# Kernel tuning notes

Measured on AMD Instinct MI355X. Metric: run time of the kernel, lower is better.

## Reference

```python
import math
import jax, jax.numpy as jnp
from jax import lax


D_MODEL = 1024
BATCH = 4
SEQ = 8192
DEPTH = 4

N_MIXERS = 3
MEM_LEN = 256
EPS = 1e-6

A_HEADS = 4
A_DQK = D_MODEL // 8
A_DV = D_MODEL // A_HEADS
A_CHUNK = 64
A_CONV = 4
A_IN = 2 * A_HEADS * A_DQK + 2 * A_HEADS * A_DV + 2 * A_HEADS

B_HEADS = 4
B_DK = D_MODEL // 8
B_DV = D_MODEL // B_HEADS
B_RANK = 16
B_TAU = 16.0
B_CHUNK = 32
B_IN = 2 * B_HEADS * B_DK + 2 * B_HEADS * B_DV + B_RANK

C_GROUP = 16
C_GROUPS = D_MODEL // C_GROUP
C_STATE = 64
DT_MIN = 1e-3
DT_MAX = 1e-1

X_HEADS = 4
X_DH = D_MODEL // X_HEADS

D_FF = ((8 * D_MODEL + 3 * 256 - 1) // (3 * 256)) * 256


F32 = jnp.float32


def rmsnorm(x, g):
    xf = x.astype(F32)
    xf = xf * lax.rsqrt(jnp.mean(xf * xf, axis=-1, keepdims=True) + EPS)
    return (xf * g.astype(F32)).astype(x.dtype)


def head_rmsnorm(h, g):
    h = h * lax.rsqrt(jnp.mean(h * h, axis=-1, keepdims=True) + EPS)
    return h.reshape(h.shape[0], h.shape[1], -1) * g.astype(F32)


def causal_dwconv(x, w):
    K = w.shape[0]
    S = x.shape[1]
    xp = jnp.pad(x, ((0, 0), (K - 1, 0), (0, 0)))
    y = xp[:, 0:S] * w[0]
    for j in range(1, K):
        y = y + xp[:, j:j + S] * w[j]
    return y


def to_chunks(t, L):
    Bsz, S, H, d = t.shape
    return t.reshape(Bsz, S // L, L, H, d).transpose(1, 0, 3, 2, 4)


def from_chunks(t):
    nc, Bsz, H, L, d = t.shape
    return t.transpose(1, 0, 3, 2, 4).reshape(Bsz, nc * L, H, d)


def mlstm_mix(xn, w_in, conv_w, gate_b, norm_g, w_out):
    Bsz, S, _ = xn.shape
    H, dk, dv, L = A_HEADS, A_DQK, A_DV, A_CHUNK
    nc = S // L
    proj = xn @ w_in
    qk, v, o, g = jnp.split(proj, [2 * H * dk, 2 * H * dk + H * dv, 2 * H * dk + 2 * H * dv], axis=-1)
    qk = jax.nn.silu(causal_dwconv(qk, conv_w)).astype(F32)
    q = qk[..., :H * dk].reshape(Bsz, S, H, dk) * (dk ** -0.5)
    k = qk[..., H * dk:].reshape(Bsz, S, H, dk)
    v = v.astype(F32).reshape(Bsz, S, H, dv)
    g = g.astype(F32) + gate_b.astype(F32)
    i_pre = g[..., :H]
    log_f = jax.nn.log_sigmoid(g[..., H:])
    gate_chunks = lambda t: t.reshape(Bsz, nc, L, H).transpose(1, 0, 3, 2)
    causal = jnp.tril(jnp.ones((L, L), dtype=bool))

    def step(carry, inp):
        C, n, m = carry
        qc, kc, vc, ic, fc = inp
        b = jnp.cumsum(fc, axis=-1)
        dmat = b[..., :, None] - b[..., None, :] + ic[..., None, :]
        dmat = jnp.where(causal, dmat, -jnp.inf)
        inter = b + m[..., None]
        m_t = jnp.maximum(inter, jnp.max(dmat, axis=-1))
        w_intra = jnp.exp(dmat - m_t[..., None])
        w_inter = jnp.exp(inter - m_t)
        s = jnp.einsum('bhtd,bhsd->bhts', qc, kc) * w_intra
        num = jnp.einsum('bhts,bhsv->bhtv', s, vc) + w_inter[..., None] * jnp.einsum('bhtd,bhdv->bhtv', qc, C)
        den = jnp.sum(s, axis=-1) + w_inter * jnp.einsum('bhtd,bhd->bht', qc, n)
        h = num / jnp.maximum(jnp.abs(den), jnp.exp(-m_t))[..., None]
        g_tot = b[..., -1]
        a = g_tot[..., None] - b + ic
        m_new = jnp.maximum(g_tot + m, jnp.max(a, axis=-1))
        decay = jnp.exp(g_tot + m - m_new)
        wa = jnp.exp(a - m_new[..., None])
        C_new = decay[..., None, None] * C + jnp.einsum('bhs,bhsd,bhsv->bhdv', wa, kc, vc)
        n_new = decay[..., None] * n + jnp.einsum('bhs,bhsd->bhd', wa, kc)
        return (C_new, n_new, m_new), h

    init = (jnp.zeros((Bsz, H, dk, dv), F32), jnp.zeros((Bsz, H, dk), F32), jnp.zeros((Bsz, H), F32))
    _, h = lax.scan(step, init, (to_chunks(q, L), to_chunks(k, L), to_chunks(v, L),
                                 gate_chunks(i_pre), gate_chunks(log_f)))
    h = head_rmsnorm(from_chunks(h), norm_g) * jax.nn.sigmoid(o.astype(F32))
    return h.astype(xn.dtype) @ w_out


def gla_mix(xn, w_in, gate_w2, gate_b, norm_g, w_out):
    Bsz, S, _ = xn.shape
    H, dk, dv, L = B_HEADS, B_DK, B_DV, B_CHUNK
    proj = xn @ w_in
    q, k, v, r, g_low = jnp.split(proj, [H * dk, 2 * H * dk, 2 * H * dk + H * dv, 2 * H * dk + 2 * H * dv], axis=-1)
    log_a = jax.nn.log_sigmoid((g_low @ gate_w2 + gate_b).astype(F32)) / B_TAU
    q = q.astype(F32).reshape(Bsz, S, H, dk) * (dk ** -0.5)
    k = k.astype(F32).reshape(Bsz, S, H, dk)
    v = v.astype(F32).reshape(Bsz, S, H, dv)
    log_a = log_a.reshape(Bsz, S, H, dk)
    causal = jnp.tril(jnp.ones((L, L), dtype=bool))

    def step(state, inp):
        qc, kc, vc, lac = inp
        b = jnp.cumsum(lac, axis=2)
        rel = b[:, :, :, None, :] - b[:, :, None, :, :]
        rel = jnp.where(causal[:, :, None], rel, -jnp.inf)
        s = jnp.einsum('bhtd,bhsd,bhtsd->bhts', qc, kc, jnp.exp(rel))
        o = jnp.einsum('bhts,bhsv->bhtv', s, vc) + jnp.einsum('bhtd,bhdv->bhtv', qc * jnp.exp(b), state)
        b_last = b[:, :, -1:, :]
        k_dec = kc * jnp.exp(b_last - b)
        state = jnp.exp(b_last[:, :, 0, :])[..., None] * state + jnp.einsum('bhsd,bhsv->bhdv', k_dec, vc)
        return state, o

    _, o = lax.scan(step, jnp.zeros((Bsz, H, dk, dv), F32),
                    (to_chunks(q, L), to_chunks(k, L), to_chunks(v, L), to_chunks(log_a, L)))
    o = head_rmsnorm(from_chunks(o), norm_g) * jax.nn.silu(r.astype(F32))
    return o.astype(xn.dtype) @ w_out


def complex_affine_combine(e1, e2):
    ar1, ai1, br1, bi1 = e1
    ar2, ai2, br2, bi2 = e2
    ar = ar1 * ar2 - ai1 * ai2
    ai = ar1 * ai2 + ai1 * ar2
    br = ar2 * br1 - ai2 * bi1 + br2
    bi = ar2 * bi1 + ai2 * br1 + bi2
    return ar, ai, br, bi


def s5_mix(xn, w_in, lam_re, lam_im, log_dt, b_re, b_im, c_re, c_im, d_skip, w_gate, b_gate, w_out):
    Bsz, S, _ = xn.shape
    G, P, Hg = C_GROUPS, C_STATE, C_GROUP
    u = (xn @ w_in).astype(F32).reshape(Bsz, S, G, Hg)
    lr = lam_re.astype(F32)
    li = lam_im.astype(F32)
    dt = jnp.exp(log_dt.astype(F32))[:, None]
    mag = jnp.exp(lr * dt)
    ab_re = mag * jnp.cos(li * dt)
    ab_im = mag * jnp.sin(li * dt)
    den = lr * lr + li * li
    z_re = ((ab_re - 1.0) * lr + ab_im * li) / den
    z_im = (ab_im * lr - (ab_re - 1.0) * li) / den
    br = b_re.astype(F32)
    bi = b_im.astype(F32)
    bb_re = z_re[..., None] * br - z_im[..., None] * bi
    bb_im = z_re[..., None] * bi + z_im[..., None] * br
    bu_re = jnp.einsum('bsgh,gph->bsgp', u, bb_re)
    bu_im = jnp.einsum('bsgh,gph->bsgp', u, bb_im)
    a_re = jnp.broadcast_to(ab_re, (1, S, G, P))
    a_im = jnp.broadcast_to(ab_im, (1, S, G, P))
    _, _, s_re, s_im = lax.associative_scan(complex_affine_combine, (a_re, a_im, bu_re, bu_im), axis=1)
    y = (jnp.einsum('bsgp,ghp->bsgh', s_re, c_re.astype(F32))
         - jnp.einsum('bsgp,ghp->bsgh', s_im, c_im.astype(F32)))
    y = y + d_skip.astype(F32).reshape(G, Hg) * u
    y = jax.nn.gelu(y.reshape(Bsz, S, G * Hg)).astype(xn.dtype)
    y = y * jax.nn.sigmoid(y @ w_gate + b_gate)
    return y @ w_out


def cross_attn(xn, memn, w_q, w_kv, w_o):
    Bsz, S, D = xn.shape
    M = memn.shape[1]
    q = (xn @ w_q).reshape(Bsz, S, X_HEADS, X_DH)
    k, v = jnp.split(memn @ w_kv, 2, axis=-1)
    k = k.reshape(Bsz, M, X_HEADS, X_DH)
    v = v.reshape(Bsz, M, X_HEADS, X_DH)
    s = jnp.einsum('bshd,bmhd->bhsm', q, k).astype(F32) * (X_DH ** -0.5)
    p = jax.nn.softmax(s, axis=-1).astype(v.dtype)
    o = jnp.einsum('bhsm,bmhd->bshd', p, v).reshape(Bsz, S, D)
    return o @ w_o


def swiglu(xn, w_gate, w_up, w_down):
    return (jax.nn.silu(xn @ w_gate) * (xn @ w_up)) @ w_down


def setup_inputs(seed: int = 0) -> dict:
    key = jax.random.key(seed)
    ks = iter(jax.random.split(key, 64))

    def nrm(shape, scale):
        return jax.random.normal(next(ks), shape, F32) * scale

    def gain(shape):
        return 1.0 + nrm(shape, 0.02)

    D = D_MODEL
    n_a = len(range(0, DEPTH, N_MIXERS))
    n_b = len(range(1, DEPTH, N_MIXERS))
    n_c = len(range(2, DEPTH, N_MIXERS))
    d = {}
    d['x'] = nrm((BATCH, SEQ, D), 1.0)
    d['mem'] = nrm((BATCH, MEM_LEN, D), 1.0)
    d['norm_mix'] = gain((DEPTH, D))
    d['norm_x'] = gain((DEPTH, D))
    d['norm_ffn'] = gain((DEPTH, D))
    d['norm_mem'] = gain((D,))
    d['norm_final'] = gain((D,))
    d['a_w_in'] = nrm((n_a, D, A_IN), D ** -0.5)
    d['a_conv_w'] = nrm((n_a, A_CONV, 2 * A_HEADS * A_DQK), A_CONV ** -0.5)
    i_bias = nrm((n_a, A_HEADS), 0.1)
    f_bias = jnp.linspace(3.0, 6.0, A_HEADS, dtype=F32)[None, :] + nrm((n_a, A_HEADS), 0.1)
    d['a_gate_b'] = jnp.concatenate([i_bias, f_bias], axis=-1)
    d['a_norm'] = gain((n_a, A_HEADS * A_DV))
    d['a_w_out'] = nrm((n_a, A_HEADS * A_DV, D), (A_HEADS * A_DV) ** -0.5)
    d['b_w_in'] = nrm((n_b, D, B_IN), D ** -0.5)
    d['b_gate_w2'] = nrm((n_b, B_RANK, B_HEADS * B_DK), B_RANK ** -0.5)
    d['b_gate_b'] = nrm((n_b, B_HEADS * B_DK), 0.1)
    d['b_norm'] = gain((n_b, B_HEADS * B_DV))
    d['b_w_out'] = nrm((n_b, B_HEADS * B_DV, D), (B_HEADS * B_DV) ** -0.5)
    d['c_w_in'] = nrm((n_c, D, D), D ** -0.5)
    d['c_lam_re'] = -0.5 + nrm((n_c, C_GROUPS, C_STATE), 0.01)
    d['c_lam_im'] = math.pi * jnp.arange(C_STATE, dtype=F32)[None, None, :] + nrm((n_c, C_GROUPS, C_STATE), 0.01)
    d['c_log_dt'] = jax.random.uniform(next(ks), (n_c, C_GROUPS), F32, math.log(DT_MIN), math.log(DT_MAX))
    d['c_b_re'] = nrm((n_c, C_GROUPS, C_STATE, C_GROUP), (2 * C_GROUP) ** -0.5)
    d['c_b_im'] = nrm((n_c, C_GROUPS, C_STATE, C_GROUP), (2 * C_GROUP) ** -0.5)
    d['c_c_re'] = nrm((n_c, C_GROUPS, C_GROUP, C_STATE), 0.25)
    d['c_c_im'] = nrm((n_c, C_GROUPS, C_GROUP, C_STATE), 0.25)
    d['c_d'] = nrm((n_c, D), 0.5)
    d['c_w_gate'] = nrm((n_c, D, D), D ** -0.5)
    d['c_b_gate'] = nrm((n_c, D), 0.02)
    d['c_w_out'] = nrm((n_c, D, D), D ** -0.5)
    d['x_w_q'] = nrm((DEPTH, D, D), D ** -0.5)
    d['x_w_kv'] = nrm((DEPTH, D, 2 * D), D ** -0.5)
    d['x_w_o'] = nrm((DEPTH, D, D), D ** -0.5)
    d['f_w_gate'] = nrm((DEPTH, D, D_FF), D ** -0.5)
    d['f_w_up'] = nrm((DEPTH, D, D_FF), D ** -0.5)
    d['f_w_down'] = nrm((DEPTH, D_FF, D), D_FF ** -0.5)
    return d


def reference(x, mem, norm_mix, norm_x, norm_ffn, norm_mem, norm_final,
              a_w_in, a_conv_w, a_gate_b, a_norm, a_w_out,
              b_w_in, b_gate_w2, b_gate_b, b_norm, b_w_out,
              c_w_in, c_lam_re, c_lam_im, c_log_dt, c_b_re, c_b_im, c_c_re, c_c_im,
              c_d, c_w_gate, c_b_gate, c_w_out,
              x_w_q, x_w_kv, x_w_o,
# ... rest of the reference not shown
```

## Files before the change

### kernel.hip

```cpp
#include <hip/hip_runtime.h>
#include <hip/hip_cooperative_groups.h>
#include <cstdio>
namespace cg = cooperative_groups;

typedef unsigned short u16;
typedef short bf16x8 __attribute__((ext_vector_type(8))) __attribute__((may_alias));
typedef short bf16x4 __attribute__((ext_vector_type(4))) __attribute__((may_alias));
typedef float f32x4 __attribute__((ext_vector_type(4))) __attribute__((may_alias));
typedef unsigned u32x4 __attribute__((ext_vector_type(4))) __attribute__((may_alias));
typedef unsigned u32x2 __attribute__((ext_vector_type(2))) __attribute__((may_alias));
#define LAS __attribute__((address_space(3)))
#define DEVI __device__ __forceinline__

constexpr int T_TOK = 32768, DM = 1024, SEQ = 8192;
constexpr int LDS_MAIN = 155648;
constexpr int LDS_BYTES = LDS_MAIN + 16;
constexpr int CH = 128;
constexpr int NCH = SEQ / CH;
constexpr int LP = 136;

constexpr size_t MiB = 1ull << 20;
constexpr size_t SZ_AIN = 3328ull * 1024 * 2, SZ_SQ = 1024ull * 1024 * 2, SZ_FGU = 5632ull * 1024 * 2, SZ_FD = 1024ull * 2816 * 2;
constexpr size_t OFF_W_AIN = 0;
constexpr size_t OFF_W_AOUT = OFF_W_AIN + 2 * SZ_AIN;
// ... 318 lines not shown
        for (int i = 0; i < 4; ++i) { v[i] = *(const f32x4*)(s + i * 256 + lane * 4); ss += v[i][0] * v[i][0] + v[i][1] * v[i][1] + v[i][2] * v[i][2] + v[i][3] * v[i][3]; }
#pragma unroll
        for (int o = 32; o > 0; o >>= 1) ss += __shfl_xor(ss, o);
        const float rs = rsqrtf(ss * (1.f / DM) + 1e-6f);
#pragma unroll
        for (int i = 0; i < 4; ++i) *(u32x2*)(dst + (size_t)r * DM + i * 256 + lane * 4) = pk4(v[i] * rs * gv[i]);
    }
}
DEVI void prep_phase(const float* src, u16* dst, float* ssq) {
    const int lane = otid() & 63, gw = obid() * 8 + (otid() >> 6), nw = gridDim.x * 8;
    for (int r = gw; r < T_TOK; r += nw) {
        const float* s = src + (size_t)r * DM; f32x4 v[4]; float ss = 0.f;
#pragma unroll
        for (int i = 0; i < 4; ++i) { v[i] = *(const f32x4*)(s + i * 256 + lane * 4); ss += v[i][0] * v[i][0] + v[i][1] * v[i][1] + v[i][2] * v[i][2] + v[i][3] * v[i][3]; }
#pragma unroll
        for (int o = 32; o > 0; o >>= 1) ss += __shfl_xor(ss, o);
#pragma unroll
        for (int i = 0; i < 4; ++i) *(u32x2*)(dst + (size_t)r * DM + i * 256 + lane * 4) = pk4(v[i]);
        if (lane == 0) *(f32x4*)(ssq + (size_t)r * 4) = (f32x4){ss, 0.f, 0.f, 0.f};
    }
}
DEVI void rms_final(float* io, const float* g) {
    const int lane = otid() & 63, gw = obid() * 8 + (otid() >> 6), nw = gridDim.x * 8;
    f32x4 gv[4];
#pragma unroll
    for (int i = 0; i < 4; ++i) gv[i] = *(const f32x4*)(g + i * 256 + lane * 4);
    for (int r = gw; r < T_TOK; r += nw) {
        float* s = io + (size_t)r * DM; f32x4 v[4]; float ss = 0.f;
#pragma unroll
        for (int i = 0; i < 4; ++i) { v[i] = *(const f32x4*)(s + i * 256 + lane * 4); ss += v[i][0] * v[i][0] + v[i][1] * v[i][1] + v[i][2] * v[i][2] + v[i][3] * v[i][3]; }
#pragma unroll
        for (int o = 32; o > 0; o >>= 1) ss += __shfl_xor(ss, o);
        const float rs = rsqrtf(ss * (1.f / DM) + 1e-6f);
#pragma unroll
        for (int i = 0; i < 4; ++i) *(f32x4*)(s + i * 256 + lane * 4) = v[i] * rs * gv[i];
    }
}

constexpr int KVP = 264;
DEVI void attn_stage(u16* img, const u16* src, int rstride, int tid) {
#pragma unroll
    for (int it = 0; it < 2; ++it) { u32x4 v[8];
#pragma unroll
        for (int k = 0; k < 8; ++k) { const int i = tid + (it * 8 + k) * 512, r = i >> 5, c8 = (i & 31) * 8; v[k] = *(const u32x4*)(src + (size_t)r * rstride + c8); }
#pragma unroll
        for (int k = 0; k < 8; ++k) { const int i = tid + (it * 8 + k) * 512, r = i >> 5, c8 = (i & 31) * 8; *(u32x4*)(img + r * KVP + c8) = v[k]; } }
}
DEVI void attn_phase(unsigned char* smem, const u16* Q, const u16* Kb, const u16* Vt, u16* O) {
    const int tid = otid(), wid = tid >> 6, lane = tid & 63, fr = lane & 15, fq = lane >> 4;
    u16* img = (u16*)smem;
    for (int item = obid(); item < 1024; item += gridDim.x) {
        const int qb = item & 63, bh = item >> 6, h = bh & 3, b = bh >> 2;
        lds_barrier();
        attn_stage(img, Kb + (size_t)(b * 256) * DM + h * 256, DM, tid);
        lds_barrier();
        bf16x8 pb[1][8]; float inv[1];
#pragma unroll
        for (int rb = 0; rb < 1; ++rb) {
            const size_t qrow = (size_t)b * SEQ + qb * 128 + rb * 128 + wid * 16 + fr;
            const u16* q = Q + qrow * DM + h * 256 + fq * 8;
            bf16x8 qf[8];
#pragma unroll
            for (int ks = 0; ks < 8; ++ks) qf[ks] = *(const bf16x8*)(q + ks * 32);
            f32x4 s[16];
#pragma unroll
            for (int kt = 0; kt < 16; ++kt) { s[kt] = (f32x4){0.f, 0.f, 0.f, 0.f};
#pragma unroll
                for (int ks = 0; ks < 8; ++ks) { const bf16x8 a = *(const bf16x8*)(img + (kt * 16 + fr) * KVP + ks * 32 + fq * 8); s[kt] = mfma16(a, qf[ks], s[kt]); } }
            float mx = -3.0e38f;
#pragma unroll
            for (int kt = 0; kt < 16; ++kt)
#pragma unroll
                for (int j = 0; j < 4; ++j) mx = fmaxf(mx, s[kt][j]);
            mx = fmaxf(mx, __shfl_xor(mx, 16)); mx = fmaxf(mx, __shfl_xor(mx, 32));
            const float sc = 0.0625f * 1.4426950408889634f; float sum = 0.f;
#pragma unroll
            for (int kt = 0; kt < 16; ++kt)
#pragma unroll
                for (int j = 0; j < 4; ++j) { const float e = __builtin_amdgcn_exp2f((s[kt][j] - mx) * sc); s[kt][j] = e; sum += e; }
            sum += __shfl_xor(sum, 16); sum += __shfl_xor(sum, 32);
            inv[rb] = 1.f / sum;
#pragma unroll
            for (int ks = 0; ks < 8; ++ks) { u32x4 w; w.x = cvt_pk(s[2 * ks][0], s[2 * ks][1]); w.y = cvt_pk(s[2 * ks][2], s[2 * ks][3]); w.z = cvt_pk(s[2 * ks + 1][0], s[2 * ks + 1][1]); w.w = cvt_pk(s[2 * ks + 1][2], s[2 * ks + 1][3]);
                pb[rb][ks] = __builtin_bit_cast(bf16x8, w); }
        }
        lds_barrier();
        attn_stage(img, Vt + (size_t)(b * 4 + h) * 256 * 256, 256, tid);
        lds_barrier();
#pragma unroll
        for (int rb = 0; rb < 1; ++rb) {
            const size_t qrow = (size_t)b * SEQ + qb * 128 + rb * 128 + wid * 16 + fr;
            u16* orow = O + qrow * DM + h * 256 + fq * 8;
            const int prow = 8 * (fr >> 2) + (fr & 3);
#pragma unroll
            for (int dp = 0; dp < 8; ++dp) { f32x4 o0 = (f32x4){0.f, 0.f, 0.f, 0.f}, o1 = o0;
#pragma unroll
                for (int ks = 0; ks < 8; ++ks) { const u16* vp = img + (dp * 32 + prow) * KVP + ks * 32 + fq * 4;
                    { const u32x2 lo = *(const u32x2*)(vp), hi = *(const u32x2*)(vp + 16); u32x4 w; w.x = lo.x; w.y = lo.y; w.z = hi.x; w.w = hi.y; o0 = mfma16(__builtin_bit_cast(bf16x8, w), pb[rb][ks], o0); }
                    { const u32x2 lo = *(const u32x2*)(vp + 4 * KVP), hi = *(const u32x2*)(vp + 4 * KVP + 16); u32x4 w; w.x = lo.x; w.y = lo.y; w.z = hi.x; w.w = hi.y; o1 = mfma16(__builtin_bit_cast(bf16x8, w), pb[rb][ks], o1); } }
                *(u32x4*)(orow + dp * 32) = pk8(o0 * inv[rb], o1 * inv[rb]); }
        }
    }
}

constexpr int L_SM = 0;
constexpr int VQP = 68;
constexpr int L_QS = 16384, L_KS = L_QS + 128 * LP * 2, L_SS = L_KS + 128 * LP * 2, L_VT = L_SS + 128 * LP * 2, L_CT = L_VT + 64 * LP * 2;
constexpr int VSP = 264;
constexpr int L_VTF = 16384, L_KT = 86016;

struct MixArgs { const u16* proj; const float* gates; const float* convw; const float* gateb; const float* w2; const float* normg; u16* states; float* dn; float* dec; u16* y; };

DEVI void mlstm_gates(const MixArgs& a, int h, size_t tok0, float* fB, float* fI) {
    const int tid = otid();
    if (tid < 128) { const float* g = a.gates + (tok0 + tid) * 16; fI[tid] = g[h] + a.gateb[h]; fB[tid] = logsigf_(g[4 + h] + a.gateb[4 + h]); }
    lds_barrier();
    if (tid < 64) { float x0 = fB[2 * tid], x1 = fB[2 * tid + 1]; float s = x0 + x1;
#pragma unroll
        for (int o = 1; o < 64; o <<= 1) { const float t = __shfl_up(s, o); if (tid >= o) s += t; }
        fB[2 * tid] = s - x1; fB[2 * tid + 1] = s; }
    lds_barrier();
}
DEVI void mlstm_conv8(const MixArgs& a, size_t tok, int pos, int ch0, float* out) {
    float accv[8];
#pragma unroll
    for (int i = 0; i < 8; ++i) accv[i] = 0.f;
#pragma unroll
    for (int j = 0; j < 4; ++j) { if (pos - 3 + j >= 0) { const bf16x8 x = *(const bf16x8*)(a.proj + (tok - 3 + j) * 3072 + ch0);
            const f32x4 w0 = *(const f32x4*)(a.convw + j * 1024 + ch0), w1 = *(const f32x4*)(a.convw + j * 1024 + ch0 + 4);
#pragma unroll
            for (int i = 0; i < 4; ++i) { accv[i] += w0[i] * bf2f((u16)x[i]); accv[4 + i] += w1[i] * bf2f((u16)x[4 + i]); } } }
#pragma unroll
    for (int i = 0; i < 8; ++i) out[i] = siluf_(accv[i]);
}
DEVI float gla_la(const float* gl, int t, const float* w2r, float gb) { float x = gb;
#pragma unroll
    for (int r = 0; r < 16; ++r) x += gl[t * 16 + r] * w2r[r];
    return logsigf_(x) * (1.f / 16.f); }

typedef short s4v_t __attribute__((ext_vector_type(4)));
DEVI bf16x8 tr_frag(const u16* img, int RS, int r0, int c0, int lane) {
    const u16* a = img + (r0 + (lane >> 4) * 8 + ((lane & 15) >> 2)) * RS + c0 + 4 * (lane & 3);
    const s4v_t lo = __builtin_amdgcn_ds_read_tr16_b64_v4i16((LAS s4v_t*)a);
    const s4v_t hi = __builtin_amdgcn_ds_read_tr16_b64_v4i16((LAS s4v_t*)(a + 4 * RS));
    bf16x8 r; r[0] = lo[0]; r[1] = lo[1]; r[2] = lo[2]; r[3] = lo[3]; r[4] = hi[0]; r[5] = hi[1]; r[6] = hi[2]; r[7] = hi[3]; return r;
}
DEVI bf16x8 tr_frag_p(const u16* img, int RS, int r0, int n, int lane) {
    const u16* a = img + (r0 + (lane >> 4) * 8 + ((lane & 15) >> 2)) * RS + 32 * (n >> 1) + 8 * (lane & 3) + 4 * (n & 1);
    const s4v_t lo = __builtin_amdgcn_ds_read_tr16_b64_v4i16((LAS s4v_t*)a);
    const s4v_t hi = __builtin_amdgcn_ds_read_tr16_b64_v4i16((LAS s4v_t*)(a + 4 * RS));
    bf16x8 r; r[0] = lo[0]; r[1] = lo[1]; r[2] = lo[2]; r[3] = lo[3]; r[4] = hi[0]; r[5] = hi[1]; r[6] = hi[2]; r[7] = hi[3]; return r;
}

template <int KIND>
DEVI void mix_state_phase(unsigned char* smem, const MixArgs a) {
    const int tid = otid(), wid = tid >> 6, lane = tid & 63, fr = lane & 15, fq = lane >> 4;
    float* fB = (float*)(smem + L_SM); float* fI = fB + 128; float* fW = fI + 128; float* seg = fW + 128; float* gl = (float*)(smem + L_SM + 4096);
    u16* VTF = (u16*)(smem + L_VTF); u16* KT = (u16*)(smem + L_KT);
    for (int item = obid(); item < 16 * NCH; item += gridDim.x) {
        const int c = item % NCH, bh = item / NCH, h = bh & 3, b = bh >> 2; const size_t tok0 = (size_t)b * SEQ + c * CH;
        lds_barrier();
        if (KIND == 0) { mlstm_gates(a, h, tok0, fB, fI); if (tid < 128) fW[tid] = __expf(fB[127] - fB[tid] + fI[tid]); lds_barrier();
#pragma unroll 4
            for (int i = tid; i < 128 * 16; i += 512) { const int t = i >> 4, c8 = (i & 15) * 8; float v[8]; mlstm_conv8(a, tok0 + t, c * CH + t, 512 + h * 128 + c8, v); const float w = fW[t];
                u32x4 pw; pw.x = cvt_pk(v[0] * w, v[1] * w); pw.y = cvt_pk(v[2] * w, v[3] * w); pw.z = cvt_pk(v[4] * w, v[5] * w); pw.w = cvt_pk(v[6] * w, v[7] * w);
                *(u32x4*)(KT + t * LP + c8) = pw; }
        } else {
#pragma unroll
            for (int k = 0; k < 4; ++k) { const int i = tid + k * 512; gl[i] = a.gates[(tok0 + (i >> 4)) * 16 + (i & 15)]; }
            { u32x4 kk[4];
#pragma unroll
              for (int k = 0; k < 4; ++k) { const int i = tid + k * 512; kk[k] = *(const u32x4*)(a.proj + (tok0 + (i >> 4)) * 3072 + 512 + h * 128 + (i & 15) * 8); }
#pragma unroll
              for (int k = 0; k < 4; ++k) { const int i = tid + k * 512; *(u32x4*)(KT + (i >> 4) * LP + (i & 15) * 8) = kk[k]; } }
            lds_barrier();
            const int ch = tid & 127, sg = tid >> 7; float w2r[16];
#pragma unroll
            for (int r = 0; r < 16; ++r) w2r[r] = a.w2[r * 512 + h * 128 + ch];
            const float gb = a.gateb[h * 128 + ch]; float ssum = 0.f;
            for (int t = sg * 32; t < sg * 32 + 32; ++t) ssum += gla_la(gl, t, w2r, gb);
            seg[sg * 128 + ch] = ssum; lds_barrier();
            float Bc = 0.f, tot = 0.f;
#pragma unroll
            for (int s2 = 0; s2 < 4; ++s2) { const float v = seg[s2 * 128 + ch]; tot += v; if (s2 < sg) Bc += v; }
            for (int t = sg * 32; t < sg * 32 + 32; ++t) { Bc += gla_la(gl, t, w2r, gb);
                const float kv = bf2f(KT[t * LP + ch]); KT[t * LP + ch] = f2bf(kv * __expf(tot - Bc)); }
            if (sg == 0) a.dec[(size_t)item * 128 + ch] = __expf(tot);
        }
        { u32x4 vv[8];
#pragma unroll
          for (int k = 0; k < 8; ++k) { const int i = tid + k * 512, t = i >> 5, c8 = (i & 31) * 8; vv[k] = *(const u32x4*)(a.proj + (tok0 + t) * 3072 + 1024 + h * 256 + c8); }
#pragma unroll
          for (int k = 0; k < 8; ++k) { const int i = tid + k * 512, t = i >> 5, c8 = (i & 31) * 8; *(u32x4*)(VTF + t * VSP + c8) = vv[k]; } }
        lds_barrier();
        f32x4 acc[2][8];
#pragma unroll
        for (int m = 0; m < 2; ++m)
#pragma unroll
            for (int n = 0; n < 8; ++n) acc[m][n] = (f32x4){0.f, 0.f, 0.f, 0.f};
#pragma unroll
        for (int ks = 0; ks < 4; ++ks) { bf16x8 af[2];
#pragma unroll
            for (int m = 0; m < 2; ++m) af[m] = tr_frag(VTF, VSP, ks * 32, wid * 32 + m * 16, lane);
#pragma unroll
            for (int n = 0; n < 8; ++n) { const bf16x8 bf = tr_frag_p(KT, LP, ks * 32, n, lane);
#pragma unroll
                for (int m = 0; m < 2; ++m) acc[m][n] = mfma16(bf, af[m], acc[m][n]); } }
        u16* st = a.states + (size_t)item * 256 * 128;
#pragma unroll
        for (int m = 0; m < 2; ++m)
#pragma unroll
            for (int n = 0; n < 8; n += 2) *(u32x4*)(st + (wid * 32 + m * 16 + fr) * 128 + n * 16 + fq * 8) = pk8(acc[m][n], acc[m][n + 1]);
        if (KIND == 0 && tid < 128) { float sum = 0.f; for (int t = 0; t < 128; ++t) sum += bf2f(KT[t * LP + tid]); a.dn[(size_t)item * 128 + tid] = sum; a.dec[(size_t)item * 128 + tid] = __expf(fB[127]); }
    }
}

DEVI void mix_scan_phase(const MixArgs a, bool with_n) {
    const int gt = obid() * 512 + otid(), nthr = gridDim.x * 512;
    for (int e = gt; e < 16 * 256 * 32; e += nthr) { const int dk4 = (e & 31) * 4, dv = (e >> 5) & 255, bh = e >> 13;
        f32x4 run = (f32x4){0.f, 0.f, 0.f, 0.f};
#pragma unroll 8
        for (int c = 0; c < NCH; ++c) { const size_t it = (size_t)bh * NCH + c; u16* sp = a.states + (it * 256 + dv) * 128 + dk4;
            const f32x4 d = *(const f32x4*)(a.dec + it * 128 + dk4); const bf16x4 x = *(const bf16x4*)sp;
            *(u32x2*)sp = pk4(run);
#pragma unroll
            for (int j = 0; j < 4; ++j) run[j] = d[j] * run[j] + bf2f((u16)x[j]); } }
    if (with_n) for (int e = gt; e < 16 * 128; e += nthr) { const int dk = e & 127, bh = e >> 7; float run = 0.f;
        for (int c = 0; c < NCH; ++c) { const size_t o = ((size_t)bh * NCH + c) * 128 + dk; const float x = a.dn[o], d = a.dec[o]; a.dn[o] = run; run = d * run + x; } }
}

template <int KIND>
DEVI void mix_out_phase(unsigned char* smem, const MixArgs a) {
    const int tid = otid(), wid = tid >> 6, lane = tid & 63, fr = lane & 15, fq = lane >> 4;
    float* fB = (float*)(smem + L_SM); float* fI = fB + 128; float* fN = fI + 128; float* seg = fN + 128; float* gl = (float*)(smem + L_SM + 4096);
    u16* QS = (u16*)(smem + L_QS); u16* KS = (u16*)(smem + L_KS); u16* SS = (u16*)(smem + L_SS); u16* VT = (u16*)(smem + L_VT); u16* CT = (u16*)(smem + L_CT);
    const int trow = wid * 16 + fr;
    for (int item = obid(); item < 16 * NCH; item += gridDim.x) {
        const int c = item % NCH, bh = item / NCH, h = bh & 3, b = bh >> 2; const size_t tok0 = (size_t)b * SEQ + c * CH;
        const size_t tok = tok0 + trow;
        bf16x8 gtv[8];
#pragma unroll
        for (int i = 0; i < 8; ++i) gtv[i] = *(const bf16x8*)(a.proj + tok * 3072 + 2048 + h * 256 + i * 32 + fq * 8);
        u32x4 pv[2][2], pc[2][2];
#define MIX_PREF(qq, bb) do { _Pragma("unroll") for (int k = 0; k < 2; ++k) { const int i = tid + k * 512; \
            pv[bb][k] = *(const u32x4*)(a.proj + (tok0 + (i >> 3)) * 3072 + 1024 + h * 256 + (qq) * 64 + (i & 7) * 8); \
            pc[bb][k] = *(const u32x4*)(a.states + ((size_t)item * 256 + (qq) * 64 + (i >> 4)) * 128 + (i & 15) * 8); } } while (0)
        MIX_PREF(0, 0); MIX_PREF(1, 1);
        lds_barrier();
        if (KIND == 0) { mlstm_gates(a, h, tok0, fB, fI); if (tid < 128) fN[tid] = a.dn[(size_t)item * 128 + tid];
#pragma unroll 4
            for (int i = tid; i < 128 * 32; i += 512) { const int t = (i >> 4) & 127, c8 = (i & 15) * 8, isk = i >> 11; float v[8];
                mlstm_conv8(a, tok0 + t, c * CH + t, isk * 512 + h * 128 + c8, v); const float sc = isk ? 1.f : 0.08838834764831845f;
                u32x4 w; w.x = cvt_pk(v[0] * sc, v[1] * sc); w.y = cvt_pk(v[2] * sc, v[3] * sc); w.z = cvt_pk(v[4] * sc, v[5] * sc); w.w = cvt_pk(v[6] * sc, v[7] * sc);
                *(u32x4*)((isk ? KS : QS) + t * LP + c8) = w; }
        } else {
#pragma unroll
            for (int k = 0; k < 4; ++k) { const int i = tid + k * 512; gl[i] = a.gates[(tok0 + (i >> 4)) * 16 + (i & 15)]; }
            { u32x4 qq[4], kk[4];
#pragma unroll
              for (int k = 0; k < 4; ++k) { const int i = tid + k * 512; const u16* pr = a.proj + (tok0 + (i >> 4)) * 3072 + h * 128 + (i & 15) * 8; qq[k] = *(const u32x4*)pr; kk[k] = *(const u32x4*)(pr + 512); }
#pragma unroll
              for (int k = 0; k < 4; ++k) { const int i = tid + k * 512; *(u32x4*)(QS + (i >> 4) * LP + (i & 15) * 8) = qq[k]; *(u32x4*)(KS + (i >> 4) * LP + (i & 15) * 8) = kk[k]; } }
            lds_barrier();
            const int ch = tid & 127, sg = tid >> 7; float w2r[16];
#pragma unroll
            for (int r = 0; r < 16; ++r) w2r[r] = a.w2[r * 512 + h * 128 + ch];
            const float gb = a.gateb[h * 128 + ch]; float ssum = 0.f;
            for (int t = sg * 32; t < sg * 32 + 32; ++t) ssum += gla_la(gl, t, w2r, gb);
            seg[sg * 128 + ch] = ssum; lds_barrier();
            float Bc = 0.f;
#pragma unroll
            for (int s2 = 0; s2 < 4; ++s2) { const float v = seg[s2 * 128 + ch]; if (s2 < sg) Bc += v; }
            for (int t = sg * 32; t < sg * 32 + 32; ++t) { Bc += gla_la(gl, t, w2r, gb);
                QS[t * LP + ch] = f2bf(bf2f(QS[t * LP + ch]) * 0.08838834764831845f * __expf(Bc)); KS[t * LP + ch] = f2bf(bf2f(KS[t * LP + ch]) * __expf(-Bc)); }
        }
        lds_barrier();
        bf16x8 qa[4];
#pragma unroll
        for (int ks = 0; ks < 4; ++ks) qa[ks] = *(const bf16x8*)(QS + trow * LP + ks * 32 + fq * 8);
        float rowsum = 0.f; const float bt = (KIND == 0) ? fB[trow] : 0.f;
        const int nmax = wid | 1;
        for (int n = 0; n <= nmax; ++n) { f32x4 s = (f32x4){0.f, 0.f, 0.f, 0.f};
            if (n <= wid) {
#pragma unroll
                for (int ks = 0; ks < 4; ++ks) { const bf16x8 kb = *(const bf16x8*)(KS + (n * 16 + fr) * LP + ks * 32 + fq * 8); s = mfma16(kb, qa[ks], s); }
#pragma unroll
                for (int j = 0; j < 4; ++j) { const int sc = n * 16 + fq * 4 + j;
                    if (sc <= trow) { if (KIND == 0) s[j] *= __expf(bt - fB[sc] + fI[sc]); } else s[j] = 0.f;
                    rowsum += s[j]; } }
            *(u32x2*)(SS + trow * LP + n * 16 + fq * 4) = pk4(s); }
        f32x4 o[16];
#pragma unroll
        for (int qv = 0; qv < 4; ++qv) {
            lds_barrier();
#pragma unroll
            for (int k = 0; k < 2; ++k) { const int i = tid + k * 512; *(u32x4*)(VT + (i >> 3) * VQP + (i & 7) * 8) = pv[qv & 1][k]; *(u32x4*)(CT + (i >> 4) * LP + (i & 15) * 8) = pc[qv & 1][k]; }
            lds_barrier();
            if (qv < 2) MIX_PREF(qv + 2, qv & 1);
#pragma unroll
            for (int n = 0; n < 4; ++n) { f32x4 ac = (f32x4){0.f, 0.f, 0.f, 0.f};
#pragma unroll
                for (int ks = 0; ks < 4; ++ks) { const bf16x8 cb = *(const bf16x8*)(CT + (32 * (n >> 1) + 8 * (fr >> 2) + 4 * (n & 1) + (fr & 3)) * LP + ks * 32 + fq * 8); ac = mfma16(cb, qa[ks], ac); }
                if (KIND == 0) ac = ac * __expf(bt);
                for (int ks = 0; ks <= (wid >> 1); ++ks) { const bf16x8 sa = *(const bf16x8*)(SS + trow * LP + ks * 32 + fq * 8); const bf16x8 vb = tr_frag_p(VT, VQP, ks * 32, n, lane); ac = mfma16(vb, sa, ac); }
                o[qv * 4 + n] = ac; }
        }
#undef MIX_PREF
        float scale = 1.f;
        if (KIND == 0) { float qn = 0.f;
#pragma unroll
            for (int i = 0; i < 32; ++i) qn += bf2f(QS[trow * LP + fq * 32 + i]) * fN[fq * 32 + i];
            qn += __shfl_xor(qn, 16); qn += __shfl_xor(qn, 32);
            rowsum += __shfl_xor(rowsum, 16); rowsum += __shfl_xor(rowsum, 32);
            const float den = rowsum + __expf(bt) * qn; scale = 1.f / fmaxf(fabsf(den), 1.f); }
        float ssq = 0.f;
#pragma unroll
        for (int i = 0; i < 16; ++i) { o[i] = o[i] * scale; ssq += o[i][0] * o[i][0] + o[i][1] * o[i][1] + o[i][2] * o[i][2] + o[i][3] * o[i][3]; }
        ssq += __shfl_xor(ssq, 16); ssq += __shfl_xor(ssq, 32);
        const float rs = rsqrtf(ssq * (1.f / 256.f) + 1e-6f);
#pragma unroll
        for (int pp = 0; pp < 8; ++pp) { const int col = h * 256 + pp * 32 + fq * 8; const f32x4 g0 = *(const f32x4*)(a.normg + col), g1 = *(const f32x4*)(a.normg + col + 4); f32x4 v0, v1;
#pragma unroll
            for (int j = 0; j < 4; ++j) { const float x0 = bf2f((u16)gtv[pp][j]), x1 = bf2f((u16)gtv[pp][4 + j]);
                v0[j] = o[2 * pp][j] * rs * g0[j] * (KIND == 0 ? sigmoidf_(x0) : siluf_(x0)); v1[j] = o[2 * pp + 1][j] * rs * g1[j] * (KIND == 0 ? sigmoidf_(x1) : siluf_(x1)); }
            *(u32x4*)(a.y + tok * DM + col) = pk8(v0, v1); }
    }
}

DEVI void s5_tables(const Params& p) {
    float* apow = (float*)(p.ws + OFF_APOW); float* bbo = (float*)(p.ws + OFF_BB);
    for (int e = obid() * 512 + otid(); e < 64 * 64; e += gridDim.x * 512) { const int g = e >> 6;
        const float lr = p.in[18][e], li = p.in[19][e]; const float dt = expf(p.in[20][g]);
        const double dlr = (double)lr * (double)dt, dli = (double)li * (double)dt;
        for (int tau = 0; tau < 34; ++tau) { const double mg = exp(dlr * tau), an = dli * tau; apow[((size_t)e * 34 + tau) * 2] = (float)(mg * cos(an)); apow[((size_t)e * 34 + tau) * 2 + 1] = (float)(mg * sin(an)); }
        const double are = exp(dlr) * cos(dli), aim = exp(dlr) * sin(dli), den = (double)lr * lr + (double)li * li;
        const double zre = ((are - 1.0) * lr + aim * li) / den, zim = (aim * lr - (are - 1.0) * li) / den;
        for (int hh = 0; hh < 16; ++hh) { const double br = p.in[21][(size_t)e * 16 + hh], bi = p.in[22][(size_t)e * 16 + hh];
            bbo[((size_t)e * 16 + hh) * 2] = (float)(zre * br - zim * bi); bbo[((size_t)e * 16 + hh) * 2 + 1] = (float)(zre * bi + zim * br); } }
}
DEVI void s5_kc(const Params& p) {
    const float* apow = (const float*)(p.ws + OFF_APOW); const float* bb = (const float*)(p.ws + OFF_BB); float* kc = (float*)(p.ws + OFF_KC);
    for (int e = obid() * 512 + otid(); e < 64 * 32 * 256; e += gridDim.x * 512) { const int h2 = e & 15, hh = (e >> 4) & 15, tau = (e >> 8) & 31, g = e >> 13; float s = 0.f;
        for (int pp = 0; pp < 64; ++pp) { const size_t gp = (size_t)g * 64 + pp; const float ar = apow[(gp * 34 + tau) * 2], ai = apow[(gp * 34 + tau) * 2 + 1];
            const float br = bb[(gp * 16 + h2) * 2], bi = bb[(gp * 16 + h2) * 2 + 1]; const float cr = p.in[23][((size_t)g * 16 + hh) * 64 + pp], ci = p.in[24][((size_t)g * 16 + hh) * 64 + pp];
            const float xr = ar * br - ai * bi, xi = ar * bi + ai * br; s += cr * xr - ci * xi; }
        kc[e] = s; }
}
DEVI void s5_fill(const Params& p) {
    const float* apow = (const float*)(p.ws + OFF_APOW); const float* bb = (const float*)(p.ws + OFF_BB); const float* kc = (const float*)(p.ws + OFF_KC);
    u16* bty = (u16*)(p.ws + OFF_BTY); u16* btg = (u16*)(p.ws + OFF_BTG);
    const int gt = obid() * 512 + otid(), nthr = gridDim.x * 512;
    for (int e = gt; e < 64 * 512 * 80; e += nthr) { const int k8 = (e % 80) * 8, n = (e / 80) & 511, g = e / (80 * 512), t = n >> 4, hh = n & 15; float v[8];
        if (k8 < 512) { const int s = k8 >> 4, h0 = k8 & 15;
#pragma unroll
            for (int j = 0; j < 8; ++j) { float x = 0.f; if (s <= t) { x = kc[(((size_t)g * 32 + (t - s)) * 16 + hh) * 16 + h0 + j]; if (s == t && h0 + j == hh) x += p.in[25][g * 16 + hh]; } v[j] = x; }
        } else { const int q0 = k8 - 512;
#pragma unroll
            for (int j = 0; j < 8; ++j) { const int q = q0 + j, pp = q & 63; const size_t gp = (size_t)g * 64 + pp; const float ar = apow[(gp * 34 + t + 1) * 2], ai = apow[(gp * 34 + t + 1) * 2 + 1];
                const float cr = p.in[23][((size_t)g * 16 + hh) * 64 + pp], ci = p.in[24][((size_t)g * 16 + hh) * 64 + pp]; v[j] = (q < 64) ? (cr * ar - ci * ai) : -(cr * ai + ci * ar); } }
        u32x4 w; w.x = cvt_pk(v[0], v[1]); w.y = cvt_pk(v[2], v[3]); w.z = cvt_pk(v[4], v[5]); w.w = cvt_pk(v[6], v[7]);
        *(u32x4*)(bty + ((size_t)g * 512 + n) * 640 + k8) = w; }
    for (int e = gt; e < 64 * 256 * 64; e += nthr) { const int k8 = (e & 63) * 8, n = (e >> 6) & 255, g = e >> 14, s = k8 >> 4, h0 = k8 & 15; float v[8];
#pragma unroll
        for (int j = 0; j < 8; ++j) { float x = 0.f; if (n < 128) { const int pp = n & 63; const size_t gp = (size_t)g * 64 + pp; const float ar = apow[(gp * 34 + 31 - s) * 2], ai = apow[(gp * 34 + 31 - s) * 2 + 1];
                const float br = bb[(gp * 16 + h0 + j) * 2], bi = bb[(gp * 16 + h0 + j) * 2 + 1]; x = (n < 64) ? (ar * br - ai * bi) : (ar * bi + ai * br); } v[j] = x; }
        u32x4 w; w.x = cvt_pk(v[0], v[1]); w.y = cvt_pk(v[2], v[3]); w.z = cvt_pk(v[4], v[5]); w.w = cvt_pk(v[6], v[7]);
        *(u32x4*)(btg + ((size_t)g * 256 + n) * 512 + k8) = w; }
}
DEVI void s5_scan(const Params& p) {
    const float* apow = (const float*)(p.ws + OFF_APOW); const float* send = (const float*)(p.ws + OFF_SEND); u16* ue = (u16*)(p.ws + OFF_UEXT);
    for (int e = obid() * 512 + otid(); e < 64 * 4 * 64; e += gridDim.x * 512) { const int pp = e & 63, b = (e >> 6) & 3, g = e >> 8;
        const float ar = apow[(((size_t)g * 64 + pp) * 34 + 32) * 2], ai = apow[(((size_t)g * 64 + pp) * 34 + 32) * 2 + 1]; float rr = 0.f, ri = 0.f;
#pragma unroll 8
        for (int c = 0; c < 256; ++c) { const size_t row = (size_t)g * 1024 + b * 256 + c; const float er = send[row * 128 + pp], ei = send[row * 128 + 64 + pp];
            ue[row * 640 + 512 + pp] = f2bf(rr); ue[row * 640 + 576 + pp] = f2bf(ri);
            const float nr = ar * rr - ai * ri + er, ni = ar * ri + ai * rr + ei; rr = nr; ri = ni; } }
}


#define XB_TMO      128
#define XB_XCNT(j)  (256  + 64 * (j))
#define XB_XSUB(j)  (1280 + 64 * (j))
#define XB_XGEN(j)  (2304 + 64 * (j))
#define XB_TOP      3328
#define XB_TOPGEN   3392
#define XCD_BAR_WORDS 3456
#define XB_SPIN_CAP (1u << 18)
DEVI unsigned xb_ld(unsigned* p)              { return __hip_atomic_load(p, __ATOMIC_RELAXED, __HIP_MEMORY_SCOPE_AGENT); }
DEVI unsigned xb_add(unsigned* p, unsigned v) { return __hip_atomic_fetch_add(p, v, __ATOMIC_RELAXED, __HIP_MEMORY_SCOPE_AGENT); }
DEVI unsigned xb_xcc_id() { return (unsigned)__builtin_amdgcn_s_getreg((3 << 11) | 20) & 0xFu; }
#define XB_SPIN(cond, bar) do { unsigned _sp = 0; while (cond) { __builtin_amdgcn_s_sleep(1); \
    if ((++_sp & 255u) == 0u) { if (xb_ld(&(bar)[XB_TMO])) break; if (_sp > XB_SPIN_CAP) { atomicAdd(&(bar)[XB_TMO], 1u); break; } } } } while (0)
struct XcdBarrier { unsigned* bar; unsigned x; volatile LAS unsigned* st; };
DEVI XcdBarrier xcd_barrier_post(unsigned* bar, volatile LAS unsigned* st) {
    XcdBarrier b; b.bar = bar; b.x = xb_xcc_id(); b.st = st;
    if (threadIdx.x == 0) (void)xb_add(&bar[XB_XCNT(b.x)], 1u);
    return b;
}
DEVI void xcd_barrier_complete(unsigned* bar, unsigned x, unsigned& nloc, unsigned& nx) {
    const unsigned G = gridDim.x * gridDim.y * gridDim.z;
    unsigned sum, cnt, mine, sp = 0u;
    for (;;) {
        sum = 0u; cnt = 0u; mine = 0u;
#pragma unroll
        for (unsigned j = 0; j < 16; ++j) { const unsigned c = xb_ld(&bar[XB_XCNT(j)]); sum += c; cnt += (c > 0u) ? 1u : 0u; mine = (j == x) ? c : mine; }
        if (sum == G) break;
        __builtin_amdgcn_s_sleep(1);
        if ((++sp & 255u) == 0u) { if (xb_ld(&bar[XB_TMO])) break; if (sp > XB_SPIN_CAP) { atomicAdd(&bar[XB_TMO], 1u); break; } }
    }
    nloc = mine > 0u ? mine : 1u; nx = cnt > 0u ? cnt : 1u;
}
DEVI void xcd_barrier(const XcdBarrier& b) {
    asm volatile("s_waitcnt vmcnt(0)" ::: "memory");
    __syncthreads();
    if (threadIdx.x == 0) {
        unsigned* bar = b.bar;
        __builtin_amdgcn_s_waitcnt(0);
        unsigned nloc = b.st[0], nx = b.st[1];
        if (nloc == 0u) { xcd_barrier_complete(bar, b.x, nloc, nx); b.st[0] = nloc; b.st[1] = nx; }
        const unsigned old = xb_add(&bar[XB_XSUB(b.x)], 1u);
        const unsigned gen = old / nloc;
        if (old + 1u == (gen + 1u) * nloc) {
            __builtin_amdgcn_fence(__ATOMIC_RELEASE, "agent");
            asm volatile("s_waitcnt vmcnt(0)" ::: "memory");
            const unsigned og = xb_add(&bar[XB_TOP], 1u);
            const unsigned tg = og / nx;
            if (og + 1u == (tg + 1u) * nx) xb_add(&bar[XB_TOPGEN], 1u);
            else XB_SPIN(xb_ld(&bar[XB_TOPGEN]) == tg, bar);
            __builtin_amdgcn_fence(__ATOMIC_ACQUIRE, "agent");
            xb_add(&bar[XB_XGEN(b.x)], 1u);
            asm volatile("s_waitcnt vmcnt(0)" ::: "memory");
        } else {
            XB_SPIN(xb_ld(&bar[XB_XGEN(b.x)]) == gen, bar);
            __builtin_amdgcn_fence(__ATOMIC_ACQUIRE, "agent");
            asm volatile("s_waitcnt vmcnt(0)" ::: "memory");
        }
    }
    __syncthreads();
}

__global__ void __launch_bounds__(512, 2) fwd_megakernel(Params p) {
    extern __shared__ __attribute__((aligned(16))) unsigned char smem[];
    cg::grid_group grid = cg::this_grid();
    LAS unsigned char* lds = (LAS unsigned char*)smem;
    unsigned char* ws = p.ws;
    u16* HN = (u16*)(ws + OFF_HN); u16* PROJ = (u16*)(ws + OFF_PROJ); float* GATES = (float*)(ws + OFF_GATES);
    float* H = p.out;
    unsigned* bar = (unsigned*)(ws + OFF_BAR);
    volatile LAS unsigned* st = (volatile LAS unsigned*)(lds + LDS_MAIN);
    if (blockIdx.x == 0) for (int i = threadIdx.x; i < XCD_BAR_WORDS; i += 512) bar[i] = 0u;
    if (threadIdx.x == 0) { st[0] = 0u; st[1] = 0u; }
// ... 98 lines not shown
```

Before: 5.955 ms.

## Prefetch next chunk inputs into registers and compute mLSTM conv from LDS

In the state and output mixer phases, the next work item's projection slices and gates are loaded into registers while the current item is computed. The mLSTM depthwise conv now reads a staged raw tile (with a 3-row halo) from LDS instead of issuing repeated global loads, and the forget-gate cumsum becomes a warp shuffle scan. The output phase narrows V/state prefetch to single buffering and defers the gate loads to lower register pressure. The cost is higher register use from the prefetch buffers and extra LDS for the raw tiles, which could reduce occupancy or cause spills.

```diff
diff --git a/kernel.hip b/kernel.hip
--- a/kernel.hip
+++ b/kernel.hip
@@ -494,28 +494,61 @@
     bf16x8 r; r[0] = lo[0]; r[1] = lo[1]; r[2] = lo[2]; r[3] = lo[3]; r[4] = hi[0]; r[5] = hi[1]; r[6] = hi[2]; r[7] = hi[3]; return r;
 }
 
+constexpr int L_RAWK = L_KT + 128 * LP * 2;
+DEVI void mlstm_conv8_lds(const u16* raw, const float* convw, int t, int c8, int ch0, float* out) {
+    float accv[8];
+#pragma unroll
+    for (int i = 0; i < 8; ++i) accv[i] = 0.f;
+#pragma unroll
+    for (int j = 0; j < 4; ++j) { const bf16x8 x = *(const bf16x8*)(raw + (t + j) * 128 + c8);
+        const f32x4 w0 = *(const f32x4*)(convw + j * 1024 + ch0), w1 = *(const f32x4*)(convw + j * 1024 + ch0 + 4);
+#pragma unroll
+        for (int i = 0; i < 4; ++i) { accv[i] += w0[i] * bf2f((u16)x[i]); accv[4 + i] += w1[i] * bf2f((u16)x[4 + i]); } }
+#pragma unroll
+    for (int i = 0; i < 8; ++i) out[i] = siluf_(accv[i]);
+}
+
 template <int KIND>
 DEVI void mix_state_phase(unsigned char* smem, const MixArgs a) {
     const int tid = otid(), wid = tid >> 6, lane = tid & 63, fr = lane & 15, fq = lane >> 4;
-    float* fB = (float*)(smem + L_SM); float* fI = fB + 128; float* fW = fI + 128; float* seg = fW + 128; float* gl = (float*)(smem + L_SM + 4096);
-    u16* VTF = (u16*)(smem + L_VTF); u16* KT = (u16*)(smem + L_KT);
+    float* fB = (float*)(smem + L_SM); float* fI = fB + 128; float* seg = fI + 256; float* gl = (float*)(smem + L_SM + 4096);
+    u16* VTF = (u16*)(smem + L_VTF); u16* KT = (u16*)(smem + L_KT); u16* RAWK = (u16*)(smem + L_RAWK);
+    u32x4 pvv[8], pkr[5]; float pg[4];
+#define ST_PREF(it_) do { const int c_ = (it_) % NCH, bh_ = (it_) / NCH, h_ = bh_ & 3, b_ = bh_ >> 2; const size_t t0_ = (size_t)b_ * SEQ + c_ * CH; \
+        _Pragma("unroll") for (int k = 0; k < 8; ++k) { const int i = tid + k * 512; pvv[k] = *(const u32x4*)(a.proj + (t0_ + (i >> 5)) * 3072 + 1024 + h_ * 256 + (i & 31) * 8); } \
+        if (KIND == 0) { _Pragma("unroll") for (int k = 0; k < 5; ++k) { const int q = tid + k * 512, rr = q >> 4; pkr[k] = (u32x4){0u, 0u, 0u, 0u}; \
+                if (q < 131 * 16 && !(c_ == 0 && rr < 3)) pkr[k] = *(const u32x4*)(a.proj + (t0_ + rr - 3) * 3072 + 512 + h_ * 128 + (q & 15) * 8); } \
+            if (tid < 128) { const float* g_ = a.gates + (t0_ + tid) * 16; pg[0] = g_[h_]; pg[1] = g_[4 + h_]; } } \
+        else { _Pragma("unroll") for (int k = 0; k < 4; ++k) { const int i = tid + k * 512; pkr[k] = *(const u32x4*)(a.proj + (t0_ + (i >> 4)) * 3072 + 512 + h_ * 128 + (i & 15) * 8); pg[k] = a.gates[(t0_ + (i >> 4)) * 16 + (i & 15)]; } } } while (0)
+    if (obid() < 16 * NCH) ST_PREF(obid());
     for (int item = obid(); item < 16 * NCH; item += gridDim.x) {
-        const int c = item % NCH, bh = item / NCH, h = bh & 3, b = bh >> 2; const size_t tok0 = (size_t)b * SEQ + c * CH;
+        const int c = item % NCH, bh = item / NCH, h = bh & 3;
         lds_barrier();
-        if (KIND == 0) { mlstm_gates(a, h, tok0, fB, fI); if (tid < 128) fW[tid] = __expf(fB[127] - fB[tid] + fI[tid]); lds_barrier();
-#pragma unroll 4
-            for (int i = tid; i < 128 * 16; i += 512) { const int t = i >> 4, c8 = (i & 15) * 8; float v[8]; mlstm_conv8(a, tok0 + t, c * CH + t, 512 + h * 128 + c8, v); const float w = fW[t];
+#pragma unroll
+        for (int k = 0; k < 8; ++k) { const int i = tid + k * 512, t = i >> 5, c8 = (i & 31) * 8; *(u32x4*)(VTF + t * VSP + c8) = pvv[k]; }
+        if (KIND == 0) {
+#pragma unroll
+            for (int k = 0; k < 5; ++k) { const int q = tid + k * 512; if (q < 131 * 16) *(u32x4*)(RAWK + (q >> 4) * 128 + (q & 15) * 8) = pkr[k]; }
+            if (tid < 128) { fI[tid] = pg[0] + a.gateb[h]; fB[tid] = logsigf_(pg[1] + a.gateb[4 + h]); }
+        } else {
+#pragma unroll
+            for (int k = 0; k < 4; ++k) { const int i = tid + k * 512; *(u32x4*)(KT + (i >> 4) * LP + (i & 15) * 8) = pkr[k]; gl[i] = pg[k]; }
+        }
+        lds_barrier();
+        if (item + (int)gridDim.x < 16 * NCH) ST_PREF(item + (int)gridDim.x);
+        (void)c;
+        if (KIND == 0) {
+            if (tid < 64) { float x0 = fB[2 * tid], x1 = fB[2 * tid + 1]; float sc = x0 + x1;
+#pragma unroll
+                for (int o = 1; o < 64; o <<= 1) { const float t = __shfl_up(sc, o); if (tid >= o) sc += t; }
+                fB[2 * tid] = sc - x1; fB[2 * tid + 1] = sc; }
+            lds_barrier();
+            const float bl = fB[127];
+#pragma unroll 2
+            for (int i = tid; i < 128 * 16; i += 512) { const int t = i >> 4, c8 = (i & 15) * 8; float v[8]; mlstm_conv8_lds(RAWK, a.convw, t, c8, 512 + h * 128 + c8, v); const float w = __expf(bl - fB[t] + fI[t]);
                 u32x4 pw; pw.x = cvt_pk(v[0] * w, v[1] * w); pw.y = cvt_pk(v[2] * w, v[3] * w); pw.z = cvt_pk(v[4] * w, v[5] * w); pw.w = cvt_pk(v[6] * w, v[7] * w);
                 *(u32x4*)(KT + t * LP + c8) = pw; }
         } else {
-#pragma unroll
-            for (int k = 0; k < 4; ++k) { const int i = tid + k * 512; gl[i] = a.gates[(tok0 + (i >> 4)) * 16 + (i & 15)]; }
-            { u32x4 kk[4];
-#pragma unroll
-              for (int k = 0; k < 4; ++k) { const int i = tid + k * 512; kk[k] = *(const u32x4*)(a.proj + (tok0 + (i >> 4)) * 3072 + 512 + h * 128 + (i & 15) * 8); }
-#pragma unroll
-              for (int k = 0; k < 4; ++k) { const int i = tid + k * 512; *(u32x4*)(KT + (i >> 4) * LP + (i & 15) * 8) = kk[k]; } }
-            lds_barrier();
             const int ch = tid & 127, sg = tid >> 7; float w2r[16];
 #pragma unroll
             for (int r = 0; r < 16; ++r) w2r[r] = a.w2[r * 512 + h * 128 + ch];
@@ -529,11 +562,6 @@
                 const float kv = bf2f(KT[t * LP + ch]); KT[t * LP + ch] = f2bf(kv * __expf(tot - Bc)); }
             if (sg == 0) a.dec[(size_t)item * 128 + ch] = __expf(tot);
         }
-        { u32x4 vv[8];
-#pragma unroll
-          for (int k = 0; k < 8; ++k) { const int i = tid + k * 512, t = i >> 5, c8 = (i & 31) * 8; vv[k] = *(const u32x4*)(a.proj + (tok0 + t) * 3072 + 1024 + h * 256 + c8); }
-#pragma unroll
-          for (int k = 0; k < 8; ++k) { const int i = tid + k * 512, t = i >> 5, c8 = (i & 31) * 8; *(u32x4*)(VTF + t * VSP + c8) = vv[k]; } }
         lds_barrier();
         f32x4 acc[2][8];
 #pragma unroll
@@ -555,6 +583,7 @@
             for (int n = 0; n < 8; n += 2) *(u32x4*)(st + (wid * 32 + m * 16 + fr) * 128 + n * 16 + fq * 8) = pk8(acc[m][n], acc[m][n + 1]);
         if (KIND == 0 && tid < 128) { float sum = 0.f; for (int t = 0; t < 128; ++t) sum += bf2f(KT[t * LP + tid]); a.dn[(size_t)item * 128 + tid] = sum; a.dec[(size_t)item * 128 + tid] = __expf(fB[127]); }
     }
+#undef ST_PREF
 }
 
 DEVI void mix_scan_phase(const MixArgs a, bool with_n) {
@@ -576,34 +605,47 @@
     const int tid = otid(), wid = tid >> 6, lane = tid & 63, fr = lane & 15, fq = lane >> 4;
     float* fB = (float*)(smem + L_SM); float* fI = fB + 128; float* fN = fI + 128; float* seg = fN + 128; float* gl = (float*)(smem + L_SM + 4096);
     u16* QS = (u16*)(smem + L_QS); u16* KS = (u16*)(smem + L_KS); u16* SS = (u16*)(smem + L_SS); u16* VT = (u16*)(smem + L_VT); u16* CT = (u16*)(smem + L_CT);
+    u16* RAW = (u16*)(smem + L_SS);
     const int trow = wid * 16 + fr;
+    u32x4 prq[9]; float pg[4];
+#define OUT_PREF(it_) do { const int c_ = (it_) % NCH, bh_ = (it_) / NCH, h_ = bh_ & 3, b_ = bh_ >> 2; const size_t t0_ = (size_t)b_ * SEQ + c_ * CH; \
+        if (KIND == 0) { _Pragma("unroll") for (int k = 0; k < 9; ++k) { const int q = tid + k * 512, rr = q >> 5; prq[k] = (u32x4){0u, 0u, 0u, 0u}; \
+                if (q < 131 * 32 && !(c_ == 0 && rr < 3)) prq[k] = *(const u32x4*)(a.proj + (t0_ + rr - 3) * 3072 + ((q >> 4) & 1) * 512 + h_ * 128 + (q & 15) * 8); } \
+            if (tid < 128) { const float* g_ = a.gates + (t0_ + tid) * 16; pg[0] = g_[h_]; pg[1] = g_[4 + h_]; pg[2] = a.dn[(size_t)(it_) * 128 + tid]; } } \
+        else { _Pragma("unroll") for (int k = 0; k < 4; ++k) { const int i = tid + k * 512; const u16* pr_ = a.proj + (t0_ + (i >> 4)) * 3072 + h_ * 128 + (i & 15) * 8; \
+                prq[k] = *(const u32x4*)pr_; prq[4 + k] = *(const u32x4*)(pr_ + 512); pg[k] = a.gates[(t0_ + (i >> 4)) * 16 + (i & 15)]; } } } while (0)
+    if (KIND == 1 && obid() < 16 * NCH) OUT_PREF(obid());
     for (int item = obid(); item < 16 * NCH; item += gridDim.x) {
         const int c = item % NCH, bh = item / NCH, h = bh & 3, b = bh >> 2; const size_t tok0 = (size_t)b * SEQ + c * CH;
+        if (KIND == 0) OUT_PREF(item);
         const size_t tok = tok0 + trow;
-        bf16x8 gtv[8];
-#pragma unroll
-        for (int i = 0; i < 8; ++i) gtv[i] = *(const bf16x8*)(a.proj + tok * 3072 + 2048 + h * 256 + i * 32 + fq * 8);
-        u32x4 pv[2][2], pc[2][2];
+        u32x4 pv[1][2], pc[1][2];
 #define MIX_PREF(qq, bb) do { _Pragma("unroll") for (int k = 0; k < 2; ++k) { const int i = tid + k * 512; \
             pv[bb][k] = *(const u32x4*)(a.proj + (tok0 + (i >> 3)) * 3072 + 1024 + h * 256 + (qq) * 64 + (i & 7) * 8); \
             pc[bb][k] = *(const u32x4*)(a.states + ((size_t)item * 256 + (qq) * 64 + (i >> 4)) * 128 + (i & 15) * 8); } } while (0)
-        MIX_PREF(0, 0); MIX_PREF(1, 1);
+        MIX_PREF(0, 0);
         lds_barrier();
-        if (KIND == 0) { mlstm_gates(a, h, tok0, fB, fI); if (tid < 128) fN[tid] = a.dn[(size_t)item * 128 + tid];
-#pragma unroll 4
+        if (KIND == 0) {
+#pragma unroll
+            for (int k = 0; k < 9; ++k) { const int q = tid + k * 512; if (q < 131 * 32) *(u32x4*)(RAW + ((q >> 4) & 1) * (131 * 128) + (q >> 5) * 128 + (q & 15) * 8) = prq[k]; }
+            if (tid < 128) { fI[tid] = pg[0] + a.gateb[h]; fB[tid] = logsigf_(pg[1] + a.gateb[4 + h]); fN[tid] = pg[2]; }
+        } else {
+#pragma unroll
+            for (int k = 0; k < 4; ++k) { const int i = tid + k * 512; *(u32x4*)(QS + (i >> 4) * LP + (i & 15) * 8) = prq[k]; *(u32x4*)(KS + (i >> 4) * LP + (i & 15) * 8) = prq[4 + k]; gl[i] = pg[k]; }
+        }
+        lds_barrier();
+        if (KIND == 1 && item + (int)gridDim.x < 16 * NCH) OUT_PREF(item + (int)gridDim.x);
+        if (KIND == 0) {
+            if (tid < 64) { float x0 = fB[2 * tid], x1 = fB[2 * tid + 1]; float sc = x0 + x1;
+#pragma unroll
+                for (int o = 1; o < 64; o <<= 1) { const float t = __shfl_up(sc, o); if (tid >= o) sc += t; }
+                fB[2 * tid] = sc - x1; fB[2 * tid + 1] = sc; }
+#pragma unroll 2
             for (int i = tid; i < 128 * 32; i += 512) { const int t = (i >> 4) & 127, c8 = (i & 15) * 8, isk = i >> 11; float v[8];
-                mlstm_conv8(a, tok0 + t, c * CH + t, isk * 512 + h * 128 + c8, v); const float sc = isk ? 1.f : 0.08838834764831845f;
+                mlstm_conv8_lds(RAW + isk * (131 * 128), a.convw, t, c8, isk * 512 + h * 128 + c8, v); const float sc = isk ? 1.f : 0.08838834764831845f;
                 u32x4 w; w.x = cvt_pk(v[0] * sc, v[1] * sc); w.y = cvt_pk(v[2] * sc, v[3] * sc); w.z = cvt_pk(v[4] * sc, v[5] * sc); w.w = cvt_pk(v[6] * sc, v[7] * sc);
                 *(u32x4*)((isk ? KS : QS) + t * LP + c8) = w; }
         } else {
-#pragma unroll
-            for (int k = 0; k < 4; ++k) { const int i = tid + k * 512; gl[i] = a.gates[(tok0 + (i >> 4)) * 16 + (i & 15)]; }
-            { u32x4 qq[4], kk[4];
-#pragma unroll
-              for (int k = 0; k < 4; ++k) { const int i = tid + k * 512; const u16* pr = a.proj + (tok0 + (i >> 4)) * 3072 + h * 128 + (i & 15) * 8; qq[k] = *(const u32x4*)pr; kk[k] = *(const u32x4*)(pr + 512); }
-#pragma unroll
-              for (int k = 0; k < 4; ++k) { const int i = tid + k * 512; *(u32x4*)(QS + (i >> 4) * LP + (i & 15) * 8) = qq[k]; *(u32x4*)(KS + (i >> 4) * LP + (i & 15) * 8) = kk[k]; } }
-            lds_barrier();
             const int ch = tid & 127, sg = tid >> 7; float w2r[16];
 #pragma unroll
             for (int r = 0; r < 16; ++r) w2r[r] = a.w2[r * 512 + h * 128 + ch];
@@ -631,14 +673,17 @@
                     if (sc <= trow) { if (KIND == 0) s[j] *= __expf(bt - fB[sc] + fI[sc]); } else s[j] = 0.f;
                     rowsum += s[j]; } }
             *(u32x2*)(SS + trow * LP + n * 16 + fq * 4) = pk4(s); }
+        bf16x8 gtv[8];
+#pragma unroll
+        for (int i = 0; i < 8; ++i) gtv[i] = *(const bf16x8*)(a.proj + tok * 3072 + 2048 + h * 256 + i * 32 + fq * 8);
         f32x4 o[16];
 #pragma unroll
         for (int qv = 0; qv < 4; ++qv) {
             lds_barrier();
 #pragma unroll
-            for (int k = 0; k < 2; ++k) { const int i = tid + k * 512; *(u32x4*)(VT + (i >> 3) * VQP + (i & 7) * 8) = pv[qv & 1][k]; *(u32x4*)(CT + (i >> 4) * LP + (i & 15) * 8) = pc[qv & 1][k]; }
+            for (int k = 0; k < 2; ++k) { const int i = tid + k * 512; *(u32x4*)(VT + (i >> 3) * VQP + (i & 7) * 8) = pv[0][k]; *(u32x4*)(CT + (i >> 4) * LP + (i & 15) * 8) = pc[0][k]; }
             lds_barrier();
-            if (qv < 2) MIX_PREF(qv + 2, qv & 1);
+            if (qv < 3) MIX_PREF(qv + 1, 0);
 #pragma unroll
             for (int n = 0; n < 4; ++n) { f32x4 ac = (f32x4){0.f, 0.f, 0.f, 0.f};
 #pragma unroll
```

Result: faster. 5.791 ms (-2.7%).
